# Kernel optimization log

Measured on AMD Instinct MI355X. Metric: run time of the kernel, lower is better.

## Reference

```python
"""Hybrid decoder trunk: 4 layers of parallel head-group token mixing + SwiGLU FFN.

Each layer: RMSNorm -> one combined input projection whose columns are split among
four mixers (chunked causal gMLP spatial gating, multi-scale causal pooling,
sliding-window GQA with attention sinks + shared T5 relative bias, stick-breaking
attention) -> per-mixer output RMSNorm -> concat -> one output projection -> residual;
then RMSNorm -> SwiGLU FFN -> residual. Final RMSNorm.

Input  x: (BATCH, SEQ, D_MODEL) float32. Output: (BATCH, SEQ, D_MODEL).
"""
import math
import jax, jax.numpy as jnp
from jax import lax

D_MODEL = 1024
BATCH = 16
SEQ = 2048
DEPTH = 4

HEAD_DIM = 64
N_MIXERS = 4
GROUP_WIDTH = D_MODEL // N_MIXERS
GROUP_HEADS = GROUP_WIDTH // HEAD_DIM
CHUNK = 128
POOL_WINDOWS = (2, 4, 8, 16)
POOL_GROUPS = len(POOL_WINDOWS)
POOL_GROUP_DIM = GROUP_WIDTH // POOL_GROUPS
WINDOW = 128
SWA_Q_HEADS = GROUP_HEADS
SWA_KV_HEADS = 2
SWA_GROUP = SWA_Q_HEADS // SWA_KV_HEADS
SB_HEADS = GROUP_HEADS
SB_BLOCK = 128
N_BUCKETS = 32
MAX_DISTANCE = 128
D_FF = ((8 * D_MODEL // 3 + 255) // 256) * 256
EPS = 1e-6

IN_SIZES = (GROUP_WIDTH, GROUP_WIDTH, GROUP_WIDTH,
            GROUP_WIDTH, SWA_KV_HEADS * HEAD_DIM, SWA_KV_HEADS * HEAD_DIM,
            GROUP_WIDTH, GROUP_WIDTH, GROUP_WIDTH)
D_IN = sum(IN_SIZES)


def _split_points():
    pts, acc = [], 0
    for s in IN_SIZES[:-1]:
        acc += s
        pts.append(acc)
    return pts


def _rmsnorm(x, g):
    xf = x.astype(jnp.float32)
    y = xf * lax.rsqrt(jnp.mean(xf * xf, axis=-1, keepdims=True) + EPS)
    return (y * g.astype(jnp.float32)).astype(x.dtype)


def _layernorm_noaffine(x):
    xf = x.astype(jnp.float32)
    mu = jnp.mean(xf, axis=-1, keepdims=True)
    xc = xf - mu
    y = xc * lax.rsqrt(jnp.mean(xc * xc, axis=-1, keepdims=True) + EPS)
    return y.astype(x.dtype)


def _chunked_sgu(u, v, w_s, b_s):
    """gMLP spatial gating unit inside 128-position chunks, causal.
    u, v: (B,S,GW); w_s: (H,CHUNK,CHUNK); b_s: (H,CHUNK)."""
    B, S, _ = u.shape
    nc = S // CHUNK
    u = jax.nn.gelu(u)
    v = _layernorm_noaffine(jax.nn.gelu(v).reshape(B, nc, CHUNK, GROUP_HEADS, HEAD_DIM))
    causal = jnp.tril(jnp.ones((CHUNK, CHUNK), w_s.dtype))
    w = w_s * causal[None]
    mix = jnp.einsum('hts,bnshd->bnthd', w, v) + b_s.T[None, None, :, :, None]
    return u * mix.reshape(B, S, GROUP_WIDTH)


def _multiscale_pool(p, w_pool, scale):
    """Trailing-window mean (windows 2,4,8,16 per channel group) minus the token,
    per-group linear map, per-channel scale. p: (B,S,GW)."""
    B, S, _ = p.shape
    pg = p.reshape(B, S, POOL_GROUPS, POOL_GROUP_DIM)
    csum = jnp.cumsum(pg.astype(jnp.float32), axis=1)
    csum = jnp.pad(csum, ((0, 0), (1, 0), (0, 0), (0, 0)))
    t = jnp.arange(S)[:, None]
    win = jnp.array(POOL_WINDOWS, jnp.int32)[None, :]
    start = jnp.maximum(t + 1 - win, 0)
    gidx = jnp.arange(POOL_GROUPS)[None, :]
    window_sum = csum[:, 1:] - csum[:, start, gidx]
    count = (t + 1 - start).astype(jnp.float32)
    pooled = window_sum / count[None, :, :, None]
    y = pooled.astype(p.dtype) - pg
    y = jnp.einsum('bsgc,gcd->bsgd', y, w_pool)
    return y.reshape(B, S, GROUP_WIDTH) * scale


def _t5_bucket(dist):
    """Causal T5 bucketing of distance t - s >= 0 into N_BUCKETS log-spaced buckets."""
    max_exact = N_BUCKETS // 2
    df = jnp.maximum(dist, 1).astype(jnp.float32)
    large = max_exact + (jnp.log(df / max_exact) / math.log(MAX_DISTANCE / max_exact)
                         * (N_BUCKETS - max_exact)).astype(jnp.int32)
    large = jnp.minimum(large, N_BUCKETS - 1)
    return jnp.where(dist < max_exact, dist, large)


def _swa_sink_attention(q, k, v, sinks, rel_bias):
    """Sliding-window (128) GQA with per-head sink logits and T5 bias, banded blocks.
    q: (B,S,GW); k,v: (B,S,KV*HD); sinks: (Hq,); rel_bias: (N_BUCKETS,Hq)."""
    B, S, _ = q.shape
    nb = S // WINDOW
    qb = q.reshape(B, nb, WINDOW, SWA_KV_HEADS, SWA_GROUP, HEAD_DIM)
    kb = k.reshape(B, nb, WINDOW, SWA_KV_HEADS, HEAD_DIM)
    vb = v.reshape(B, nb, WINDOW, SWA_KV_HEADS, HEAD_DIM)
    pad = ((0, 0), (1, 0), (0, 0), (0, 0), (0, 0))
    k2 = jnp.concatenate([jnp.pad(kb, pad)[:, :-1], kb], axis=2)
    v2 = jnp.concatenate([jnp.pad(vb, pad)[:, :-1], vb], axis=2)
    logits = jnp.einsum('bnqhgd,bnkhd->bnhgqk', qb, k2,
                        preferred_element_type=jnp.float32) * (HEAD_DIM ** -0.5)
    dist = (jnp.arange(WINDOW)[:, None] + WINDOW) - jnp.arange(2 * WINDOW)[None, :]
    in_window = (dist >= 0) & (dist < WINDOW)
    bias = rel_bias.astype(jnp.float32)[_t5_bucket(jnp.clip(dist, 0, WINDOW - 1))]
    bias = bias.transpose(2, 0, 1).reshape(SWA_KV_HEADS, SWA_GROUP, WINDOW, 2 * WINDOW)
    not_pad = (jnp.arange(nb)[:, None] > 0) | (jnp.arange(2 * WINDOW)[None, :] >= WINDOW)
    mask = in_window[None] & not_pad[:, None, :]
    logits = jnp.where(mask[None, :, None, None], logits + bias, -1e30)
    sink = jnp.broadcast_to(sinks.astype(jnp.float32).reshape(SWA_KV_HEADS, SWA_GROUP, 1, 1),
                            logits.shape[:-1] + (1,))
    probs = jax.nn.softmax(jnp.concatenate([logits, sink], axis=-1), axis=-1)[..., :-1]
    out = jnp.einsum('bnhgqk,bnkhd->bnqhgd', probs.astype(v.dtype), v2)
    return out.reshape(B, S, GROUP_WIDTH)


def _stick_breaking_attention(q, k, v):
    """Strictly causal stick-breaking attention, swept in 128-query blocks.
    A[t,s] = sigmoid(z_ts) * prod_{s<j<t} (1 - sigmoid(z_tj)), in log space.
    q,k,v: (B,S,GW)."""
    B, S, _ = q.shape
    nb = S // SB_BLOCK
    kh = k.reshape(B, S, SB_HEADS, HEAD_DIM)
    vh = v.reshape(B, S, SB_HEADS, HEAD_DIM)
    qb = q.reshape(B, nb, SB_BLOCK, SB_HEADS, HEAD_DIM).transpose(1, 0, 2, 3, 4)
    key_pos = jnp.arange(S)
    scale = HEAD_DIM ** -0.5

    def block(args):
        qblk, n = args
        z = jnp.einsum('bqhd,bkhd->bhqk', qblk, kh,
                       preferred_element_type=jnp.float32) * scale
        q_pos = n * SB_BLOCK + jnp.arange(SB_BLOCK)
        causal = key_pos[None, :] < q_pos[:, None]
        log_1m = jnp.where(causal, jax.nn.log_sigmoid(-z), 0.0)
        tail = lax.cumsum(log_1m, axis=3, reverse=True) - log_1m
        w = jnp.where(causal, jnp.exp(jax.nn.log_sigmoid(z) + tail), 0.0)
        return jnp.einsum('bhqk,bkhd->bqhd', w.astype(v.dtype), vh)

    out = lax.map(block, (qb, jnp.arange(nb)))
    return out.transpose(1, 0, 2, 3, 4).reshape(B, S, GROUP_WIDTH)


def setup_inputs(seed: int = 0) -> dict:
    key = jax.random.key(seed)
    ks = jax.random.split(key, 16)
    f32 = jnp.float32
    nrm = lambda k, shape, s: jax.random.normal(k, shape, f32) * s
    return {
        "x": jax.random.normal(ks[0], (BATCH, SEQ, D_MODEL), f32),
        "w_in": nrm(ks[1], (DEPTH, D_MODEL, D_IN), D_MODEL ** -0.5),
        "w_out": nrm(ks[2], (DEPTH, D_MODEL, D_MODEL), D_MODEL ** -0.5),
        "sgu_w": nrm(ks[3], (DEPTH, GROUP_HEADS, CHUNK, CHUNK), CHUNK ** -0.5),
        "sgu_b": 1.0 + nrm(ks[4], (DEPTH, GROUP_HEADS, CHUNK), 0.02),
        "pool_w": nrm(ks[5], (DEPTH, POOL_GROUPS, POOL_GROUP_DIM, POOL_GROUP_DIM), POOL_GROUP_DIM ** -0.5),
        "pool_scale": 1.0 + nrm(ks[6], (DEPTH, GROUP_WIDTH), 0.02),
        "swa_sinks": nrm(ks[7], (DEPTH, SWA_Q_HEADS), 1.0),
        "rel_bias": nrm(ks[8], (N_BUCKETS, SWA_Q_HEADS), 0.5),
        "mix_out_gain": 1.0 + nrm(ks[9], (DEPTH, D_MODEL), 0.02),
        "norm_mix": 1.0 + nrm(ks[10], (DEPTH, D_MODEL), 0.02),
        "norm_ffn": 1.0 + nrm(ks[11], (DEPTH, D_MODEL), 0.02),
        "w_gate_up": nrm(ks[12], (DEPTH, D_MODEL, 2 * D_FF), D_MODEL ** -0.5),
        "w_down": nrm(ks[13], (DEPTH, D_FF, D_MODEL), D_FF ** -0.5),
        "norm_final": 1.0 + nrm(ks[14], (D_MODEL,), 0.02),
    }


def reference(x, w_in, w_out, sgu_w, sgu_b, pool_w, pool_scale, swa_sinks, rel_bias,
              mix_out_gain, norm_mix, norm_ffn, w_gate_up, w_down, norm_final):
    B, S, _ = x.shape
    splits = _split_points()
    for l in range(DEPTH):
        h = _rmsnorm(x, norm_mix[l])
        proj = h @ w_in[l]
        a_u, a_v, b_in, c_q, c_k, c_v, d_q, d_k, d_v = jnp.split(proj, splits, axis=-1)
        y_a = _chunked_sgu(a_u, a_v, sgu_w[l], sgu_b[l])
        y_b = _multiscale_pool(b_in, pool_w[l], pool_scale[l])
        y_c = _swa_sink_attention(c_q, c_k, c_v, swa_sinks[l], rel_bias)
        y_d = _stick_breaking_attention(d_q, d_k, d_v)
        ycat = jnp.stack([y_a, y_b, y_c, y_d], axis=2)
        ycat = _rmsnorm(ycat, mix_out_gain[l].reshape(N_MIXERS, GROUP_WIDTH))
        x = x + ycat.reshape(B, S, D_MODEL) @ w_out[l]
        h = _rmsnorm(x, norm_ffn[l])
        gate, up = jnp.split(h @ w_gate_up[l], 2, axis=-1)
        x = x + (jax.nn.silu(gate) * up) @ w_down[l]
    return _rmsnorm(x, norm_final)
```

## Files before the change

### kernel.hip

```cpp
#include <hip/hip_runtime.h>
#include <hip/hip_cooperative_groups.h>
#include <cstdio>
#include <cstdint>
namespace cg = cooperative_groups;
namespace pg8 {
#define PG8_LAS __attribute__((address_space(3)))
typedef unsigned short bf16_t;
typedef short bf16x8 __attribute__((ext_vector_type(8)));
typedef float f32x4 __attribute__((ext_vector_type(4)));
typedef unsigned u32x4 __attribute__((ext_vector_type(4)));
constexpr int BM = 256, BK = 64, HALF = 128, HTB = HALF * BK * 2  , STAGE_BYTES = 8 * HTB, NXCD = 8, WGM = 8;

__host__ __device__ __forceinline__ int lds_byte(int r, int c) { const int st = (r >> 4) * 2 + (c >> 5), rr = r & 15, cc = c & 31, ob = rr * 64 + cc * 2; return st * 1024 + (ob ^ (((ob >> 9) & 1) << 5)); }
__host__ __device__ __forceinline__ void stage_rc(int b, int& R, int& C) { const int st = b / 1024, sb = b % 1024, swz = sb ^ (((sb >> 9) & 1) << 5); R = (st >> 1) * 16 + swz / 64; C = (st & 1) * 32 + (swz % 64) / 2; }
__host__ __device__ __forceinline__ int perm32(int rho) { const int n = rho >> 4, i = rho & 15; return 8 * (i >> 2) + 4 * n + (i & 3); }

struct Unit { int pm, pn; };
struct Gemm { const bf16_t* A; const bf16_t* Bt; int M, N, K; };

struct StaticOrder {
    int nM, nN, nwg, G, c;
    __host__ __device__ void init(int M, int N, int G_, int c_) { nM = M / BM; nN = N / BM; nwg = nM * nN; G = G_; c = c_; }
    __host__ __device__ bool next(int i, Unit& u) const {
        const long L = (long)i * G + c; if (L >= nwg) return false;
// ... 225 lines not shown
            for (int m = 0; m < 4; ++m) { const int row = row0 + ai * HALF + m * 16; const size_t off = (size_t)row * DM + col0; float q = 0.f;
#pragma unroll
                for (int bj = 0; bj < 2; ++bj) { f32x4 r0, r1;
                    if (xin32) { r0 = *(const f32x4*)(xin32 + off + bj * HALF); r1 = *(const f32x4*)(xin32 + off + bj * HALF + 4); }
                    else { const u32x4 t = *(const u32x4*)(xb + off + bj * HALF); r0 = (f32x4){bflo(t.x), bfhi(t.x), bflo(t.y), bfhi(t.y)}; r1 = (f32x4){bflo(t.z), bfhi(t.z), bflo(t.w), bfhi(t.w)}; }
                    const f32x4 v0 = r0 + acc[ai][bj][m][0], v1 = r1 + acc[ai][bj][m][1];
                    q += ssq4(v0) + ssq4(v1);
                    if (xout32) { *(f32x4*)(xout32 + off + bj * HALF) = v0; *(f32x4*)(xout32 + off + bj * HALF + 4) = v1; }
                    else { u32x4 w; w.x = pk2(v0[0], v0[1]); w.y = pk2(v0[2], v0[3]); w.z = pk2(v1[0], v1[1]); w.w = pk2(v1[2], v1[3]); *(u32x4*)(xb + off + bj * HALF) = w; } }
                q += __shfl_xor(q, 16); q += __shfl_xor(q, 32);
                if (fq == 0) P[(ai * HALF + wr * 64 + m * 16 + fr) * 4 + wc] = q;
                if (m & 1) CFENCE(); }
        asm volatile("s_waitcnt lgkmcnt(0)" ::: "memory"); __builtin_amdgcn_s_barrier(); asm volatile("" ::: "memory");
        const int t = wr * 256 + wc * 64 + fq * 16 + fr;
        if (t < 256) { const f32x4 pp = *(const LAS f32x4*)(P + t * 4); ss[(size_t)(u.pm * BM + t) * 4 + u.pn] = (pp.x + pp.y) + (pp.z + pp.w); }
    }
};
}

__device__ __forceinline__ void transpose_item(const float* W, int K, int N, bf16_t* WT, const float* gain, int mode, LAS float* scr, int item, int lane) {
    const int nblk = N / 32, kb = item / nblk, nb = item % nblk, k0 = 64 * kb, n0 = 32 * nb;
    const int c = lane & 7;
    f32x4 g0 = {1.f, 1.f, 1.f, 1.f}, g1 = {1.f, 1.f, 1.f, 1.f};
    if (gain) { g0 = *(const f32x4*)(gain + k0 + 8 * c); g1 = *(const f32x4*)(gain + k0 + 8 * c + 4); }
    const float* src = W + (size_t)(k0 + (lane >> 5)) * N + n0 + (lane & 31);
    float v[32];
#pragma unroll
    for (int i = 0; i < 32; ++i) v[i] = __builtin_nontemporal_load(src + (size_t)(2 * i) * N);
#pragma unroll
    for (int i = 0; i < 32; ++i) scr[(2 * i + (lane >> 5)) * 33 + (lane & 31)] = v[i];
    LDSWAIT();
#pragma unroll
    for (int j = 0; j < 4; ++j) { const int n = (lane >> 3) + 8 * j, gn = n0 + n; const LAS float* s = scr + (8 * c) * 33 + n;
        float cs = 1.0f; int row = gn;
        if (mode == 1) { if ((gn >= 768 && gn < 1024) || (gn >= 1280 && gn < 1536)) cs = 0.125f; }
        if (mode == 2) { const int jj = gn < DFF ? gn : gn - DFF; row = 256 * (jj >> 7) + (jj & 127) + (gn < DFF ? 0 : 128); }
        u32x4 o; o.x = pk2(s[0 * 33] * g0[0] * cs, s[1 * 33] * g0[1] * cs); o.y = pk2(s[2 * 33] * g0[2] * cs, s[3 * 33] * g0[3] * cs); o.z = pk2(s[4 * 33] * g1[0] * cs, s[5 * 33] * g1[1] * cs); o.w = pk2(s[6 * 33] * g1[2] * cs, s[7 * 33] * g1[3] * cs);
        *(u32x4*)(WT + (size_t)row * K + k0 + 8 * c) = o; }
    LDSWAIT();
}
__device__ __forceinline__ float wave_sum(float v) {
#pragma unroll
    for (int o = 1; o < 64; o <<= 1) v += __shfl_xor(v, o);
    return v;
}

struct Params {
    const float *x, *w_in, *w_out, *sgu_w, *sgu_b, *pool_w, *pool_scale, *swa_sinks, *rel_bias, *mix_out_gain, *norm_mix, *norm_ffn, *w_gate_up, *w_down, *norm_final;
    float* out; unsigned char* ws;
};


__device__ __forceinline__ void st4(bf16_t* p, const f32x4 y) { u32x2 o; o.x = pk2(y[0], y[1]); o.y = pk2(y[2], y[3]); *(u32x2*)p = o; }
__device__ __forceinline__ void rescale4(bf16_t* p, float rs) {
    const unsigned long long v = __hip_atomic_load((unsigned long long*)p, __ATOMIC_RELAXED, __HIP_MEMORY_SCOPE_AGENT); const unsigned lo = (unsigned)v, hi = (unsigned)(v >> 32);
    u32x2 o; o.x = pk2(bflo(lo) * rs, bfhi(lo) * rs); o.y = pk2(bflo(hi) * rs, bfhi(hi) * rs); *(u32x2*)p = o;
}
#define VMWAIT() asm volatile("s_waitcnt vmcnt(0)" ::: "memory")

__device__ __forceinline__ void mixer_A(LAS unsigned char* L, const bf16_t* proj, const bf16_t* sguw, const float* sgub, bf16_t* ycat, int b, int ch, int tid, int lane, int w) {
    constexpr int VTS = 136;
    LAS bf16_t* VT = (LAS bf16_t*)L;
    const size_t row0 = (size_t)b * SEQ + ch * 128;
    {
        const int tok = tid >> 2, h = tid & 3;
        const bf16_t* src = proj + (row0 + tok) * DIN + 256 + h * 64;
        float v[64]; float s = 0.f;
#pragma unroll
        for (int i = 0; i < 8; ++i) { const u32x4 t = *(const u32x4*)(src + 8 * i);
            v[8 * i + 0] = bflo(t.x); v[8 * i + 1] = bfhi(t.x); v[8 * i + 2] = bflo(t.y); v[8 * i + 3] = bfhi(t.y); v[8 * i + 4] = bflo(t.z); v[8 * i + 5] = bfhi(t.z); v[8 * i + 6] = bflo(t.w); v[8 * i + 7] = bfhi(t.w); }
#pragma unroll
        for (int i = 0; i < 64; ++i) s += v[i];
        const float mean = s * (1.0f / 64.0f); float s2 = 0.f;
#pragma unroll
        for (int i = 0; i < 64; ++i) { v[i] -= mean; s2 += v[i] * v[i]; }
        const float rstd = rsqrtf(s2 * (1.0f / 64.0f) + EPS);
        LAS bf16_t* dst = VT + (h * 64) * VTS + tok;
#pragma unroll
        for (int i = 0; i < 64; ++i) dst[i * VTS] = f2bf(v[i] * rstd);
    }
    __syncthreads();
    const int c = lane & 15, q = lane >> 4, wv = tid >> 6;
    const int nks = (w >> 1) + 1;
    const size_t trow = row0 + 16 * wv + c; float ssq = 0.f;
    bf16_t* yrow = ycat + trow * DM + 0 + 4 * q;
    const bf16_t* urow = proj + trow * DIN + 4 * q;
    const LAS bf16_t* vbase = VT + c * VTS + 8 * q;
    const bf16_t* wbase = sguw + (size_t)(16 * wv + c) * 128 + 8 * q;
#pragma unroll 1
    for (int h = 0; h < 4; ++h) {
        f32x4 acc[4];
#pragma unroll
        for (int n = 0; n < 4; ++n) acc[n] = (f32x4){0.f, 0.f, 0.f, 0.f};
#pragma unroll
        for (int ks = 0; ks < 4; ++ks) if (ks < nks) {
            const bf16x8 bfrag = *(const bf16x8*)(wbase + h * 128 * 128 + 32 * ks);
#pragma unroll
            for (int n = 0; n < 4; ++n) { const bf16x8 a = *(const LAS bf16x8*)(vbase + (h * 64 + 16 * n) * VTS + 32 * ks); acc[n] = MFMA16(a, bfrag, acc[n]); }
        }
        const float bias = sgub[h * 128 + 16 * wv + c];
#pragma unroll
        for (int n = 0; n < 4; ++n) { const u32x2 uu = *(const u32x2*)(urow + h * 64 + 16 * n);
            f32x4 y; y[0] = bflo(uu.x) * (acc[n][0] + bias); y[1] = bfhi(uu.x) * (acc[n][1] + bias); y[2] = bflo(uu.y) * (acc[n][2] + bias); y[3] = bfhi(uu.y) * (acc[n][3] + bias);
            ssq += ssq4(y); st4(yrow + h * 64 + 16 * n, y); }
    }
    ssq += __shfl_xor(ssq, 16); ssq += __shfl_xor(ssq, 32);
    const float rs = rsqrtf(ssq * (1.0f / 256.0f) + EPS);
    VMWAIT();
#pragma unroll 4
    for (int i = 0; i < 16; ++i) rescale4(yrow + 16 * i, rs);
}

__device__ __forceinline__ void mixer_B(LAS unsigned char* L, const bf16_t* proj, const bf16_t* pwt, const float* pscale, bf16_t* ycat, int b, int ch, int tid, int lane, int w) {
    constexpr int YS = 264;
    LAS bf16_t* Y = (LAS bf16_t*)L;
    const size_t row0 = (size_t)b * SEQ + ch * 128;
    {
        const int tok = tid >> 2, g = tid & 3; const int win = 2 << g; const int tseq = ch * 128 + tok; const int cnt = (tseq + 1 < win) ? (tseq + 1) : win;
        const float inv = 1.0f / (float)cnt;
#pragma unroll 1
        for (int hf = 0; hf < 2; ++hf) {
            const bf16_t* src = proj + (row0 + tok) * DIN + 512 + g * 64 + hf * 32;
            float p0[32], s[32];
#pragma unroll
            for (int i = 0; i < 4; ++i) { const u32x4 t = *(const u32x4*)(src + 8 * i);
                p0[8 * i + 0] = bflo(t.x); p0[8 * i + 1] = bfhi(t.x); p0[8 * i + 2] = bflo(t.y); p0[8 * i + 3] = bfhi(t.y); p0[8 * i + 4] = bflo(t.z); p0[8 * i + 5] = bfhi(t.z); p0[8 * i + 6] = bflo(t.w); p0[8 * i + 7] = bfhi(t.w); }
#pragma unroll
            for (int i = 0; i < 32; ++i) s[i] = p0[i];
#pragma unroll 1
            for (int j = 1; j < cnt; ++j) { const bf16_t* sj = src - (size_t)j * DIN;
#pragma unroll
                for (int i = 0; i < 4; ++i) { const u32x4 t = *(const u32x4*)(sj + 8 * i);
                    s[8 * i + 0] += bflo(t.x); s[8 * i + 1] += bfhi(t.x); s[8 * i + 2] += bflo(t.y); s[8 * i + 3] += bfhi(t.y); s[8 * i + 4] += bflo(t.z); s[8 * i + 5] += bfhi(t.z); s[8 * i + 6] += bflo(t.w); s[8 * i + 7] += bfhi(t.w); } }
#pragma unroll
            for (int i = 0; i < 4; ++i) { u32x4 o; o.x = pk2(s[8 * i + 0] * inv - p0[8 * i + 0], s[8 * i + 1] * inv - p0[8 * i + 1]); o.y = pk2(s[8 * i + 2] * inv - p0[8 * i + 2], s[8 * i + 3] * inv - p0[8 * i + 3]);
                o.z = pk2(s[8 * i + 4] * inv - p0[8 * i + 4], s[8 * i + 5] * inv - p0[8 * i + 5]); o.w = pk2(s[8 * i + 6] * inv - p0[8 * i + 6], s[8 * i + 7] * inv - p0[8 * i + 7]);
                *(LAS u32x4*)(Y + tok * YS + g * 64 + hf * 32 + 8 * i) = o; }
        }
    }
    __syncthreads();
    const int c = lane & 15, q = lane >> 4, wv = tid >> 6;
    const size_t trow = row0 + 16 * wv + c; float ssq = 0.f;
    bf16_t* yrow = ycat + trow * DM + 256 + 4 * q;
    const LAS bf16_t* ybase = Y + (16 * wv + c) * YS + 8 * q;
    const bf16_t* pbase = pwt + (size_t)c * 64 + 8 * q;
#pragma unroll 1
    for (int g = 0; g < 4; ++g) {
        f32x4 acc[4];
#pragma unroll
        for (int n = 0; n < 4; ++n) acc[n] = (f32x4){0.f, 0.f, 0.f, 0.f};
#pragma unroll
        for (int ks = 0; ks < 2; ++ks) { const bf16x8 bfrag = *(const LAS bf16x8*)(ybase + g * 64 + 32 * ks);
#pragma unroll
            for (int n = 0; n < 4; ++n) { const bf16x8 a = *(const bf16x8*)(pbase + (g * 64 + 16 * n) * 64 + 32 * ks); acc[n] = MFMA16(a, bfrag, acc[n]); } }
#pragma unroll
        for (int n = 0; n < 4; ++n) { const f32x4 sc = *(const f32x4*)(pscale + g * 64 + 16 * n + 4 * q); const f32x4 y = acc[n] * sc; ssq += ssq4(y); st4(yrow + g * 64 + 16 * n, y); }
    }
    ssq += __shfl_xor(ssq, 16); ssq += __shfl_xor(ssq, 32);
    const float rs = rsqrtf(ssq * (1.0f / 256.0f) + EPS);
    VMWAIT();
#pragma unroll 4
    for (int i = 0; i < 16; ++i) rescale4(yrow + 16 * i, rs);
}

__device__ __forceinline__ void mixer_C(LAS unsigned char* L, const bf16_t* proj, const float* sinks, const float* rel_bias, bf16_t* ycat, int b, int qb, int tid, int lane, int w) {
    constexpr int KS = 72, VS = 280, SS = 164;
    const int wv = tid >> 6;
    LAS bf16_t* KL = (LAS bf16_t*)L;
    LAS bf16_t* VT = (LAS bf16_t*)(L + 36864);
    LAS float* S = (LAS float*)(L + 72704) + wv * 16 * SS;
    LAS float* BT = (LAS float*)(L + 156672);
    const size_t row0 = (size_t)b * SEQ + qb * 128;
    {
        const int j = tid >> 7, dist = tid & 127; int bucket = dist;
        if (dist >= 16) { const int lg = 16 + (int)(__logf((float)dist * (1.0f / 16.0f)) / 2.0794415416798357f * 16.0f); bucket = lg < 31 ? lg : 31; }
        BT[j * 128 + dist] = rel_bias[bucket * 4 + j];
    }
    const int c = lane & 15, q = lane >> 4;
    const size_t trow = row0 + 16 * wv + c; float ssq = 0.f;
    bf16_t* yrow = ycat + trow * DM + 512 + 4 * q;
    const LAS bf16_t* kbase = KL + (16 * wv + c) * KS + 8 * q;
    const LAS bf16_t* vbase = VT + c * VS + 16 * wv + 8 * q;
    LAS float* swr = S + c * SS + 4 * q;
    const LAS bf16_t* wrd = (const LAS bf16_t*)(S + c * SS) + 8 * q;
    const int row = lane >> 2, seg = lane & 3;
    LAS float* srd = S + row * SS + 40 * seg;
#pragma unroll 1
    for (int kvh = 0; kvh < 2; ++kvh) {
        __syncthreads();
        {
            const int key = tid >> 1, half = tid & 1; const bool okk = (qb > 0) || (key >= 128);
            const bf16_t* ksrc = proj + (row0 - 128 + key) * DIN + 1024 + kvh * 64 + half * 32;
            const bf16_t* vsrc = ksrc + 128;
            LAS bf16_t* vdst = VT + (half * 32) * VS + key;
#pragma unroll
            for (int i = 0; i < 4; ++i) { u32x4 kk = {0u, 0u, 0u, 0u}, vv = {0u, 0u, 0u, 0u};
                if (okk) { kk = *(const u32x4*)(ksrc + 8 * i); vv = *(const u32x4*)(vsrc + 8 * i); }
                *(LAS u32x4*)(KL + key * KS + half * 32 + 8 * i) = kk;
                vdst[(8 * i + 0) * VS] = (bf16_t)(vv.x & 0xffffu); vdst[(8 * i + 1) * VS] = (bf16_t)(vv.x >> 16); vdst[(8 * i + 2) * VS] = (bf16_t)(vv.y & 0xffffu); vdst[(8 * i + 3) * VS] = (bf16_t)(vv.y >> 16);
                vdst[(8 * i + 4) * VS] = (bf16_t)(vv.z & 0xffffu); vdst[(8 * i + 5) * VS] = (bf16_t)(vv.z >> 16); vdst[(8 * i + 6) * VS] = (bf16_t)(vv.w & 0xffffu); vdst[(8 * i + 7) * VS] = (bf16_t)(vv.w >> 16); }
            if (tid < 64) {
#pragma unroll
                for (int i = 0; i < 3; ++i) *(LAS u32x4*)(VT + tid * VS + 256 + 8 * i) = (u32x4){0u, 0u, 0u, 0u}; }
        }
        __syncthreads();
#pragma unroll 1
        for (int g = 0; g < 2; ++g) { const int j = 2 * kvh + g;
            bf16x8 qf[2];
#pragma unroll
            for (int ks = 0; ks < 2; ++ks) qf[ks] = *(const bf16x8*)(proj + trow * DIN + 768 + j * 64 + 32 * ks + 8 * q);
#pragma unroll
            for (int kti = 0; kti < 9; ++kti) { f32x4 s = {0.f, 0.f, 0.f, 0.f};
#pragma unroll
                for (int ks = 0; ks < 2; ++ks) { const bf16x8 a = *(const LAS bf16x8*)(kbase + 16 * kti * KS + 32 * ks); s = MFMA16(a, qf[ks], s); }
                *(LAS f32x4*)(swr + 16 * kti) = s; }
            LDSWAIT();
            { const float sink = sinks[j]; const LAS float* bt = BT + j * 128;
                int zz; asm volatile("v_mov_b32 %0, 0" : "=v"(zz));
                const int rowz = row + zz; const int klo = (qb > 0) ? (rowz + 1) : max(rowz + 1, 128 - 16 * w), khi = rowz + 128;
                float lg[40]; float mx = sink;
#pragma unroll
                for (int i4 = 0; i4 < 10; ++i4) { const f32x4 sv = *(const LAS f32x4*)(srd + 4 * i4);
#pragma unroll
                    for (int e = 0; e < 4; ++e) { const int kl = 40 * seg + 4 * i4 + e; const int dist = 128 + rowz - kl; const bool valid = (unsigned)(kl - klo) <= (unsigned)(khi - klo);
                        const int dcl = dist & 127; const float bb = bt[dcl];
                        const float v = valid ? (sv[e] + bb) : -1e30f; lg[4 * i4 + e] = v; mx = fmaxf(mx, v); } }
                mx = fmaxf(mx, __shfl_xor(mx, 1)); mx = fmaxf(mx, __shfl_xor(mx, 2));
                float sum = 0.f;
#pragma unroll
                for (int i = 0; i < 40; ++i) { const float p = (lg[i] > -1e29f) ? fexp(lg[i] - mx) : 0.f; lg[i] = p; sum += p; }
                sum += __shfl_xor(sum, 1); sum += __shfl_xor(sum, 2);
                const float inv = 1.0f / (sum + fexp(sink - mx));
                LDSWAIT();
                LAS bf16_t* Wr = (LAS bf16_t*)(S + row * SS) + 40 * seg;
#pragma unroll
                for (int i8 = 0; i8 < 5; ++i8) { u32x4 o; o.x = pk2(lg[8 * i8 + 0] * inv, lg[8 * i8 + 1] * inv); o.y = pk2(lg[8 * i8 + 2] * inv, lg[8 * i8 + 3] * inv); o.z = pk2(lg[8 * i8 + 4] * inv, lg[8 * i8 + 5] * inv); o.w = pk2(lg[8 * i8 + 6] * inv, lg[8 * i8 + 7] * inv);
                    *(LAS u32x4*)(Wr + 8 * i8) = o; }
            }
            LDSWAIT();
            f32x4 acc[4];
#pragma unroll
            for (int n = 0; n < 4; ++n) acc[n] = (f32x4){0.f, 0.f, 0.f, 0.f};
#pragma unroll
            for (int ks = 0; ks < 5; ++ks) { const bf16x8 bfrag = *(const LAS bf16x8*)(wrd + 32 * ks);
#pragma unroll
                for (int n = 0; n < 4; ++n) { const bf16x8 a = *(const LAS bf16x8*)(vbase + 16 * n * VS + 32 * ks); acc[n] = MFMA16(a, bfrag, acc[n]); } }
            LDSWAIT();
#pragma unroll
            for (int n = 0; n < 4; ++n) { ssq += ssq4(acc[n]); st4(yrow + j * 64 + 16 * n, acc[n]); }
        }
    }
    ssq += __shfl_xor(ssq, 16); ssq += __shfl_xor(ssq, 32);
    const float rs = rsqrtf(ssq * (1.0f / 256.0f) + EPS);
    VMWAIT();
#pragma unroll 4
    for (int i = 0; i < 16; ++i) rescale4(yrow + 16 * i, rs);
}

__device__ __forceinline__ void mixer_D(LAS unsigned char* L, const bf16_t* proj, bf16_t* ycat, int b, int qb64, int tid, int lane, int w) {
    constexpr int KS = 264, VS = 72, SS = 68, WS = 72;
    const int wv = tid >> 6;
    LAS bf16_t* KL = (LAS bf16_t*)L;
    LAS bf16_t* VT = (LAS bf16_t*)(L + 33792);
    LAS float* S = (LAS float*)(L + 70656) + wv * 16 * SS;
    LAS bf16_t* Wl = (LAS bf16_t*)(L + 105472) + wv * 16 * WS;
    LAS float* RED = (LAS float*)(L + 123904);
    volatile LAS unsigned* FLG = (volatile LAS unsigned*)(L + 124416);
    const int rg = wv & 3, hp = wv >> 2, c = lane & 15, q = lane >> 4;
    const size_t seq0 = (size_t)b * SEQ; const size_t trow = seq0 + qb64 * 64 + 16 * rg + c;
    bf16x8 qf[2][2];
#pragma unroll
    for (int hh = 0; hh < 2; ++hh)
#pragma unroll
        for (int ks = 0; ks < 2; ++ks) qf[hh][ks] = *(const bf16x8*)(proj + trow * DIN + 1280 + (2 * hp + hh) * 64 + 32 * ks + 8 * q);
    f32x4 acc[2][4];
#pragma unroll
    for (int hh = 0; hh < 2; ++hh)
#pragma unroll
        for (int n = 0; n < 4; ++n) acc[hh][n] = (f32x4){0.f, 0.f, 0.f, 0.f};
    float carry[2] = {0.f, 0.f};
    const int srow = lane >> 2, seg = lane & 3, qloc = 16 * rg + srow;
    const LAS bf16_t* kbase = KL + c * KS + hp * 128 + 8 * q;
    const LAS bf16_t* vbase = VT + (hp * 128 + c) * VS + 8 * q;
    LAS float* swr = S + c * SS + 4 * q;
    const LAS float* srd = S + srow * SS + 16 * seg;
    LAS bf16_t* wwr = Wl + srow * WS + 16 * seg;
    const LAS bf16_t* wrd = Wl + c * WS + 8 * q;
    const int skey = tid >> 3, spart = tid & 7;
    const bf16_t* ksrc0 = proj + (seq0 + skey) * DIN + 1536 + spart * 32;
    LAS bf16_t* kdst = KL + skey * KS + spart * 32;
    LAS bf16_t* vdst = VT + (spart * 32) * VS + skey;
    if (tid < 2) FLG[tid] = 0u;
    int it = 0;
#pragma unroll 1
    for (int kt = qb64; kt >= 0; --kt, ++it) {
        __syncthreads();
        if (it > 0 && FLG[(it - 1) & 1] == 0u) break;
        {
            const bf16_t* ksrc = ksrc0 + (size_t)kt * 64 * DIN;
            const bf16_t* vsrc = ksrc + 256;
#pragma unroll
            for (int i = 0; i < 4; ++i) { const u32x4 kk = *(const u32x4*)(ksrc + 8 * i), vv = *(const u32x4*)(vsrc + 8 * i);
                *(LAS u32x4*)(kdst + 8 * i) = kk;
                vdst[(8 * i + 0) * VS] = (bf16_t)(vv.x & 0xffffu); vdst[(8 * i + 1) * VS] = (bf16_t)(vv.x >> 16); vdst[(8 * i + 2) * VS] = (bf16_t)(vv.y & 0xffffu); vdst[(8 * i + 3) * VS] = (bf16_t)(vv.y >> 16);
                vdst[(8 * i + 4) * VS] = (bf16_t)(vv.z & 0xffffu); vdst[(8 * i + 5) * VS] = (bf16_t)(vv.z >> 16); vdst[(8 * i + 6) * VS] = (bf16_t)(vv.w & 0xffffu); vdst[(8 * i + 7) * VS] = (bf16_t)(vv.w >> 16); }
        }
        __syncthreads();
        if (tid == 0) FLG[(it + 1) & 1] = 0u;
        const bool diag = (kt == qb64);
#pragma unroll
        for (int hh = 0; hh < 2; ++hh) {
#pragma unroll
            for (int kti = 0; kti < 4; ++kti) { f32x4 s = {0.f, 0.f, 0.f, 0.f};
#pragma unroll
                for (int ks = 0; ks < 2; ++ks) { const bf16x8 a = *(const LAS bf16x8*)(kbase + 16 * kti * KS + hh * 64 + 32 * ks); s = MFMA16(a, qf[hh][ks], s); }
                *(LAS f32x4*)(swr + 16 * kti) = s; }
            LDSWAIT();
            {
                float z[16], cs[16];
#pragma unroll
                for (int i4 = 0; i4 < 4; ++i4) { const f32x4 sv = *(const LAS f32x4*)(srd + 4 * i4); z[4 * i4 + 0] = sv[0]; z[4 * i4 + 1] = sv[1]; z[4 * i4 + 2] = sv[2]; z[4 * i4 + 3] = sv[3]; }
                float run = 0.f;
#pragma unroll
                for (int i = 15; i >= 0; --i) { const bool valid = !diag || (16 * seg + i < qloc);
                    const float zz = z[i]; const float e = fexp(-fabsf(zz)); const float sp = fmaxf(zz, 0.f) + __logf(1.0f + e);
                    run += valid ? sp : 0.f; cs[i] = run; }
                const int lb = lane & ~3;
                const float t0 = __shfl(run, lb + 0), t1 = __shfl(run, lb + 1), t2 = __shfl(run, lb + 2), t3 = __shfl(run, lb + 3);
                const float off = carry[hh] + (seg < 1 ? t1 : 0.f) + (seg < 2 ? t2 : 0.f) + (seg < 3 ? t3 : 0.f);
                carry[hh] += (t0 + t1) + (t2 + t3);
                float wvv[16];
#pragma unroll
                for (int i = 0; i < 16; ++i) { const bool valid = !diag || (16 * seg + i < qloc); wvv[i] = valid ? fexp(z[i] - (off + cs[i])) : 0.f; }
                u32x4 o0, o1; o0.x = pk2(wvv[0], wvv[1]); o0.y = pk2(wvv[2], wvv[3]); o0.z = pk2(wvv[4], wvv[5]); o0.w = pk2(wvv[6], wvv[7]); o1.x = pk2(wvv[8], wvv[9]); o1.y = pk2(wvv[10], wvv[11]); o1.z = pk2(wvv[12], wvv[13]); o1.w = pk2(wvv[14], wvv[15]);
                *(LAS u32x4*)(wwr) = o0; *(LAS u32x4*)(wwr + 8) = o1;
            }
            LDSWAIT();
#pragma unroll
            for (int ks = 0; ks < 2; ++ks) { const bf16x8 bfrag = *(const LAS bf16x8*)(wrd + 32 * ks);
#pragma unroll
                for (int n = 0; n < 4; ++n) { const bf16x8 a = *(const LAS bf16x8*)(vbase + (hh * 64 + 16 * n) * VS + 32 * ks); acc[hh][n] = MFMA16(a, bfrag, acc[hh][n]); } }
            LDSWAIT();
        }
        if (__builtin_amdgcn_ballot_w64(fminf(carry[0], carry[1]) < 32.0f) != 0ull) { if (lane == 0) FLG[it & 1] = 1u; }
    }
    float ssq = 0.f;
#pragma unroll
    for (int hh = 0; hh < 2; ++hh)
#pragma unroll
        for (int n = 0; n < 4; ++n) ssq += ssq4(acc[hh][n]);
    ssq += __shfl_xor(ssq, 16); ssq += __shfl_xor(ssq, 32);
    __syncthreads();
    if (q == 0) RED[(16 * rg + c) * 2 + hp] = ssq;
    __syncthreads();
    const float tot = RED[(16 * rg + c) * 2 + 0] + RED[(16 * rg + c) * 2 + 1];
    const float rs = rsqrtf(tot * (1.0f / 256.0f) + EPS);
    bf16_t* yrow = ycat + trow * DM + 768 + hp * 128 + 4 * q;
#pragma unroll
    for (int hh = 0; hh < 2; ++hh)
#pragma unroll
        for (int n = 0; n < 4; ++n) st4(yrow + hh * 64 + 16 * n, acc[hh][n] * rs);
}

#define XB_TMO      128
#define XB_XCNT(j)  (256  + 64 * (j))
#define XB_XSUB(j)  (1280 + 64 * (j))
#define XB_XGEN(j)  (2304 + 64 * (j))
#define XB_TOP      3328
#define XB_TOPGEN   3392
#define XCD_BAR_WORDS 3456
#define XB_SPIN_CAP (1u << 18)

__device__ __forceinline__ unsigned xb_ld(unsigned* p)              { return __hip_atomic_load(p, __ATOMIC_RELAXED, __HIP_MEMORY_SCOPE_AGENT); }
__device__ __forceinline__ unsigned xb_add(unsigned* p, unsigned v) { return __hip_atomic_fetch_add(p, v, __ATOMIC_RELAXED, __HIP_MEMORY_SCOPE_AGENT); }
__device__ __forceinline__ unsigned xb_xcc_id() { return (unsigned)__builtin_amdgcn_s_getreg((3 << 11) | 20) & 0xFu; }
#define XB_SPIN(cond, bar) do { unsigned _sp = 0; while (cond) { __builtin_amdgcn_s_sleep(1); \
    if ((++_sp & 255u) == 0u) { if (xb_ld(&(bar)[XB_TMO])) break; if (_sp > XB_SPIN_CAP) { atomicAdd(&(bar)[XB_TMO], 1u); break; } } } } while (0)

struct XcdBarrier {
    unsigned* bar; unsigned x;
    volatile LAS unsigned* st;
};

__device__ __forceinline__ XcdBarrier xcd_barrier_post(unsigned* bar, volatile LAS unsigned* st) {
    XcdBarrier b; b.bar = bar; b.x = xb_xcc_id(); b.st = st;
    if (threadIdx.x == 0) (void)xb_add(&bar[XB_XCNT(b.x)], 1u);
    return b;
}
__device__ __forceinline__ void xcd_barrier_complete(unsigned* bar, unsigned x, unsigned& nloc, unsigned& nx) {
    const unsigned G = gridDim.x * gridDim.y * gridDim.z;
    unsigned sum, cnt, mine, sp = 0u;
    for (;;) {
        sum = 0u; cnt = 0u; mine = 0u;
#pragma unroll
// ... 180 lines not shown
```

Baseline: 3.713 ms.

## Use ds_read_tr for V operands, register prefetch, and keep mixer outputs in registers

V tiles in mixers A, C and D are now stored row-major in LDS with vector stores, and the transposed MFMA operands are read with ds_read_tr16_b64, replacing scalar transposed LDS writes. Mixer outputs stay in registers until the RMS scale is known, so the global read-back and rescale pass is gone. Mixer B stages its pooling window in LDS instead of re-reading global memory per tap. Mixer C/D K/V and weight loads are prefetched into registers to overlap with compute. The cost is higher register pressure, which could lower occupancy, and a larger LDS footprint.

```diff
diff --git a/kernel.hip b/kernel.hip
--- a/kernel.hip
+++ b/kernel.hip
@@ -301,16 +301,30 @@
 
 
 __device__ __forceinline__ void st4(bf16_t* p, const f32x4 y) { u32x2 o; o.x = pk2(y[0], y[1]); o.y = pk2(y[2], y[3]); *(u32x2*)p = o; }
-__device__ __forceinline__ void rescale4(bf16_t* p, float rs) {
-    const unsigned long long v = __hip_atomic_load((unsigned long long*)p, __ATOMIC_RELAXED, __HIP_MEMORY_SCOPE_AGENT); const unsigned lo = (unsigned)v, hi = (unsigned)(v >> 32);
-    u32x2 o; o.x = pk2(bflo(lo) * rs, bfhi(lo) * rs); o.y = pk2(bflo(hi) * rs, bfhi(hi) * rs); *(u32x2*)p = o;
-}
 #define VMWAIT() asm volatile("s_waitcnt vmcnt(0)" ::: "memory")
+typedef short v4i16_t __attribute__((ext_vector_type(4)));
+__device__ __forceinline__ bf16x8 tr_frag(const LAS bf16_t* p, int rows4) {
+    const v4i16_t lo = __builtin_amdgcn_ds_read_tr16_b64_v4i16((LAS v4i16_t*)p);
+    const v4i16_t hi = __builtin_amdgcn_ds_read_tr16_b64_v4i16((LAS v4i16_t*)(p + rows4));
+    return (bf16x8){lo[0], lo[1], lo[2], lo[3], hi[0], hi[1], hi[2], hi[3]};
+}
 
 __device__ __forceinline__ void mixer_A(LAS unsigned char* L, const bf16_t* proj, const bf16_t* sguw, const float* sgub, bf16_t* ycat, int b, int ch, int tid, int lane, int w) {
-    constexpr int VTS = 136;
-    LAS bf16_t* VT = (LAS bf16_t*)L;
+    constexpr int VS = 264;
+    LAS bf16_t* VL = (LAS bf16_t*)L;
     const size_t row0 = (size_t)b * SEQ + ch * 128;
+    const int c = lane & 15, q = lane >> 4, wv = tid >> 6;
+    const int nks = (w >> 1) + 1;
+    const size_t trow = row0 + 16 * wv + c;
+    const bf16_t* wbase = sguw + (size_t)(16 * wv + c) * 128 + 8 * q;
+    const bf16_t* urow = proj + trow * DIN + 4 * q;
+    bf16x8 bw[4][4]; u32x2 uu[4][4]; float bias[4];
+#pragma unroll
+    for (int h = 0; h < 4; ++h) { bias[h] = sgub[h * 128 + 16 * wv + c];
+#pragma unroll
+        for (int ks = 0; ks < 4; ++ks) if (ks < nks) bw[h][ks] = *(const bf16x8*)(wbase + h * 128 * 128 + 32 * ks);
+#pragma unroll
+        for (int n = 0; n < 4; ++n) uu[h][n] = *(const u32x2*)(urow + h * 64 + 16 * n); }
     {
         const int tok = tid >> 2, h = tid & 3;
         const bf16_t* src = proj + (row0 + tok) * DIN + 256 + h * 64;
@@ -324,62 +338,67 @@
 #pragma unroll
         for (int i = 0; i < 64; ++i) { v[i] -= mean; s2 += v[i] * v[i]; }
         const float rstd = rsqrtf(s2 * (1.0f / 64.0f) + EPS);
-        LAS bf16_t* dst = VT + (h * 64) * VTS + tok;
-#pragma unroll
-        for (int i = 0; i < 64; ++i) dst[i * VTS] = f2bf(v[i] * rstd);
+        LAS bf16_t* dst = VL + tok * VS + h * 64;
+#pragma unroll
+        for (int i = 0; i < 8; ++i) { u32x4 o; o.x = pk2(v[8 * i + 0] * rstd, v[8 * i + 1] * rstd); o.y = pk2(v[8 * i + 2] * rstd, v[8 * i + 3] * rstd); o.z = pk2(v[8 * i + 4] * rstd, v[8 * i + 5] * rstd); o.w = pk2(v[8 * i + 6] * rstd, v[8 * i + 7] * rstd);
+            *(LAS u32x4*)(dst + 8 * i) = o; }
     }
     __syncthreads();
-    const int c = lane & 15, q = lane >> 4, wv = tid >> 6;
-    const int nks = (w >> 1) + 1;
-    const size_t trow = row0 + 16 * wv + c; float ssq = 0.f;
-    bf16_t* yrow = ycat + trow * DM + 0 + 4 * q;
-    const bf16_t* urow = proj + trow * DIN + 4 * q;
-    const LAS bf16_t* vbase = VT + c * VTS + 8 * q;
-    const bf16_t* wbase = sguw + (size_t)(16 * wv + c) * 128 + 8 * q;
-#pragma unroll 1
+    const LAS bf16_t* vbase = VL + (8 * q + (c >> 2)) * VS + 4 * (c & 3);
+    f32x4 yv[4][4]; float ssq = 0.f;
+#pragma unroll
     for (int h = 0; h < 4; ++h) {
-        f32x4 acc[4];
-#pragma unroll
-        for (int n = 0; n < 4; ++n) acc[n] = (f32x4){0.f, 0.f, 0.f, 0.f};
+#pragma unroll
+        for (int n = 0; n < 4; ++n) yv[h][n] = (f32x4){0.f, 0.f, 0.f, 0.f};
 #pragma unroll
         for (int ks = 0; ks < 4; ++ks) if (ks < nks) {
-            const bf16x8 bfrag = *(const bf16x8*)(wbase + h * 128 * 128 + 32 * ks);
-#pragma unroll
-            for (int n = 0; n < 4; ++n) { const bf16x8 a = *(const LAS bf16x8*)(vbase + (h * 64 + 16 * n) * VTS + 32 * ks); acc[n] = MFMA16(a, bfrag, acc[n]); }
+#pragma unroll
+            for (int n = 0; n < 4; ++n) { const bf16x8 a = tr_frag(vbase + 32 * ks * VS + h * 64 + 16 * n, 4 * VS); yv[h][n] = MFMA16(a, bw[h][ks], yv[h][n]); }
         }
-        const float bias = sgub[h * 128 + 16 * wv + c];
-#pragma unroll
-        for (int n = 0; n < 4; ++n) { const u32x2 uu = *(const u32x2*)(urow + h * 64 + 16 * n);
-            f32x4 y; y[0] = bflo(uu.x) * (acc[n][0] + bias); y[1] = bfhi(uu.x) * (acc[n][1] + bias); y[2] = bflo(uu.y) * (acc[n][2] + bias); y[3] = bfhi(uu.y) * (acc[n][3] + bias);
-            ssq += ssq4(y); st4(yrow + h * 64 + 16 * n, y); }
+#pragma unroll
+        for (int n = 0; n < 4; ++n) { const u32x2 u2 = uu[h][n];
+            f32x4 y; y[0] = bflo(u2.x) * (yv[h][n][0] + bias[h]); y[1] = bfhi(u2.x) * (yv[h][n][1] + bias[h]); y[2] = bflo(u2.y) * (yv[h][n][2] + bias[h]); y[3] = bfhi(u2.y) * (yv[h][n][3] + bias[h]);
+            yv[h][n] = y; ssq += ssq4(y); }
     }
     ssq += __shfl_xor(ssq, 16); ssq += __shfl_xor(ssq, 32);
     const float rs = rsqrtf(ssq * (1.0f / 256.0f) + EPS);
-    VMWAIT();
-#pragma unroll 4
-    for (int i = 0; i < 16; ++i) rescale4(yrow + 16 * i, rs);
+    bf16_t* yrow = ycat + trow * DM + 0 + 4 * q;
+#pragma unroll
+    for (int h = 0; h < 4; ++h)
+#pragma unroll
+        for (int n = 0; n < 4; ++n) st4(yrow + h * 64 + 16 * n, yv[h][n] * rs);
 }
 
 __device__ __forceinline__ void mixer_B(LAS unsigned char* L, const bf16_t* proj, const bf16_t* pwt, const float* pscale, bf16_t* ycat, int b, int ch, int tid, int lane, int w) {
     constexpr int YS = 264;
-    LAS bf16_t* Y = (LAS bf16_t*)L;
+    LAS bf16_t* PL = (LAS bf16_t*)L;
+    LAS bf16_t* Y = (LAS bf16_t*)(L + 76032);
     const size_t row0 = (size_t)b * SEQ + ch * 128;
+    {
+        u32x4 t[9];
+#pragma unroll
+        for (int i = 0; i < 9; ++i) { const int id = tid + 512 * i, r = id >> 5, cc = id & 31; t[i] = (u32x4){0u, 0u, 0u, 0u};
+            if (id < 143 * 32 && (ch > 0 || r >= 15)) t[i] = *(const u32x4*)(proj + (row0 - 15 + r) * DIN + 512 + 8 * cc); }
+#pragma unroll
+        for (int i = 0; i < 9; ++i) { const int id = tid + 512 * i, r = id >> 5, cc = id & 31; if (id < 143 * 32) *(LAS u32x4*)(PL + r * YS + 8 * cc) = t[i]; }
+    }
+    __syncthreads();
     {
         const int tok = tid >> 2, g = tid & 3; const int win = 2 << g; const int tseq = ch * 128 + tok; const int cnt = (tseq + 1 < win) ? (tseq + 1) : win;
         const float inv = 1.0f / (float)cnt;
 #pragma unroll 1
         for (int hf = 0; hf < 2; ++hf) {
-            const bf16_t* src = proj + (row0 + tok) * DIN + 512 + g * 64 + hf * 32;
+            const LAS bf16_t* src = PL + (tok + 15) * YS + g * 64 + hf * 32;
             float p0[32], s[32];
 #pragma unroll
-            for (int i = 0; i < 4; ++i) { const u32x4 t = *(const u32x4*)(src + 8 * i);
+            for (int i = 0; i < 4; ++i) { const u32x4 t = *(const LAS u32x4*)(src + 8 * i);
                 p0[8 * i + 0] = bflo(t.x); p0[8 * i + 1] = bfhi(t.x); p0[8 * i + 2] = bflo(t.y); p0[8 * i + 3] = bfhi(t.y); p0[8 * i + 4] = bflo(t.z); p0[8 * i + 5] = bfhi(t.z); p0[8 * i + 6] = bflo(t.w); p0[8 * i + 7] = bfhi(t.w); }
 #pragma unroll
             for (int i = 0; i < 32; ++i) s[i] = p0[i];
 #pragma unroll 1
-            for (int j = 1; j < cnt; ++j) { const bf16_t* sj = src - (size_t)j * DIN;
-#pragma unroll
-                for (int i = 0; i < 4; ++i) { const u32x4 t = *(const u32x4*)(sj + 8 * i);
+            for (int j = 1; j < cnt; ++j) { const LAS bf16_t* sj = src - j * YS;
+#pragma unroll
+                for (int i = 0; i < 4; ++i) { const u32x4 t = *(const LAS u32x4*)(sj + 8 * i);
                     s[8 * i + 0] += bflo(t.x); s[8 * i + 1] += bfhi(t.x); s[8 * i + 2] += bflo(t.y); s[8 * i + 3] += bfhi(t.y); s[8 * i + 4] += bflo(t.z); s[8 * i + 5] += bfhi(t.z); s[8 * i + 6] += bflo(t.w); s[8 * i + 7] += bfhi(t.w); } }
 #pragma unroll
             for (int i = 0; i < 4; ++i) { u32x4 o; o.x = pk2(s[8 * i + 0] * inv - p0[8 * i + 0], s[8 * i + 1] * inv - p0[8 * i + 1]); o.y = pk2(s[8 * i + 2] * inv - p0[8 * i + 2], s[8 * i + 3] * inv - p0[8 * i + 3]);
@@ -390,78 +409,77 @@
     __syncthreads();
     const int c = lane & 15, q = lane >> 4, wv = tid >> 6;
     const size_t trow = row0 + 16 * wv + c; float ssq = 0.f;
-    bf16_t* yrow = ycat + trow * DM + 256 + 4 * q;
     const LAS bf16_t* ybase = Y + (16 * wv + c) * YS + 8 * q;
     const bf16_t* pbase = pwt + (size_t)c * 64 + 8 * q;
-#pragma unroll 1
+    f32x4 yv[4][4];
+#pragma unroll
     for (int g = 0; g < 4; ++g) {
-        f32x4 acc[4];
-#pragma unroll
-        for (int n = 0; n < 4; ++n) acc[n] = (f32x4){0.f, 0.f, 0.f, 0.f};
+#pragma unroll
+        for (int n = 0; n < 4; ++n) yv[g][n] = (f32x4){0.f, 0.f, 0.f, 0.f};
 #pragma unroll
         for (int ks = 0; ks < 2; ++ks) { const bf16x8 bfrag = *(const LAS bf16x8*)(ybase + g * 64 + 32 * ks);
 #pragma unroll
-            for (int n = 0; n < 4; ++n) { const bf16x8 a = *(const bf16x8*)(pbase + (g * 64 + 16 * n) * 64 + 32 * ks); acc[n] = MFMA16(a, bfrag, acc[n]); } }
-#pragma unroll
-        for (int n = 0; n < 4; ++n) { const f32x4 sc = *(const f32x4*)(pscale + g * 64 + 16 * n + 4 * q); const f32x4 y = acc[n] * sc; ssq += ssq4(y); st4(yrow + g * 64 + 16 * n, y); }
+            for (int n = 0; n < 4; ++n) { const bf16x8 a = *(const bf16x8*)(pbase + (g * 64 + 16 * n) * 64 + 32 * ks); yv[g][n] = MFMA16(a, bfrag, yv[g][n]); } }
+#pragma unroll
+        for (int n = 0; n < 4; ++n) { const f32x4 sc = *(const f32x4*)(pscale + g * 64 + 16 * n + 4 * q); yv[g][n] = yv[g][n] * sc; ssq += ssq4(yv[g][n]); }
     }
     ssq += __shfl_xor(ssq, 16); ssq += __shfl_xor(ssq, 32);
     const float rs = rsqrtf(ssq * (1.0f / 256.0f) + EPS);
-    VMWAIT();
-#pragma unroll 4
-    for (int i = 0; i < 16; ++i) rescale4(yrow + 16 * i, rs);
+    bf16_t* yrow = ycat + trow * DM + 256 + 4 * q;
+#pragma unroll
+    for (int g = 0; g < 4; ++g)
+#pragma unroll
+        for (int n = 0; n < 4; ++n) st4(yrow + g * 64 + 16 * n, yv[g][n] * rs);
 }
 
 __device__ __forceinline__ void mixer_C(LAS unsigned char* L, const bf16_t* proj, const float* sinks, const float* rel_bias, bf16_t* ycat, int b, int qb, int tid, int lane, int w) {
-    constexpr int KS = 72, VS = 280, SS = 164;
+    constexpr int KS = 72, SS = 164;
     const int wv = tid >> 6;
     LAS bf16_t* KL = (LAS bf16_t*)L;
-    LAS bf16_t* VT = (LAS bf16_t*)(L + 36864);
-    LAS float* S = (LAS float*)(L + 72704) + wv * 16 * SS;
-    LAS float* BT = (LAS float*)(L + 156672);
+    LAS bf16_t* VL = (LAS bf16_t*)(L + 36864);
+    LAS float* S = (LAS float*)(L + 76032) + wv * 16 * SS;
+    LAS float* BT = (LAS float*)(L + 160000);
     const size_t row0 = (size_t)b * SEQ + qb * 128;
+    const int c = lane & 15, q = lane >> 4;
+    const size_t trow = row0 + 16 * wv + c;
+    const int skey = tid >> 1, shalf = tid & 1; const bool okk = (qb > 0) || (skey >= 128);
+    const bf16_t* ksrc = proj + (row0 - 128 + skey) * DIN + 1024 + shalf * 32;
+    u32x4 kr[4], vr[4];
+#pragma unroll
+    for (int i = 0; i < 4; ++i) { kr[i] = (u32x4){0u, 0u, 0u, 0u}; vr[i] = (u32x4){0u, 0u, 0u, 0u}; if (okk) { kr[i] = *(const u32x4*)(ksrc + 8 * i); vr[i] = *(const u32x4*)(ksrc + 128 + 8 * i); } }
+    bf16x8 qf[4][2];
+#pragma unroll
+    for (int j = 0; j < 4; ++j)
+#pragma unroll
+        for (int ks = 0; ks < 2; ++ks) qf[j][ks] = *(const bf16x8*)(proj + trow * DIN + 768 + j * 64 + 32 * ks + 8 * q);
     {
         const int j = tid >> 7, dist = tid & 127; int bucket = dist;
         if (dist >= 16) { const int lg = 16 + (int)(__logf((float)dist * (1.0f / 16.0f)) / 2.0794415416798357f * 16.0f); bucket = lg < 31 ? lg : 31; }
         BT[j * 128 + dist] = rel_bias[bucket * 4 + j];
-    }
-    const int c = lane & 15, q = lane >> 4;
-    const size_t trow = row0 + 16 * wv + c; float ssq = 0.f;
-    bf16_t* yrow = ycat + trow * DM + 512 + 4 * q;
+        if (tid < 144) *(LAS u32x4*)(VL + 256 * KS + 8 * tid) = (u32x4){0u, 0u, 0u, 0u};
+    }
     const LAS bf16_t* kbase = KL + (16 * wv + c) * KS + 8 * q;
-    const LAS bf16_t* vbase = VT + c * VS + 16 * wv + 8 * q;
+    const LAS bf16_t* vbase = VL + (16 * wv + 8 * q + (c >> 2)) * KS + 4 * (c & 3);
     LAS float* swr = S + c * SS + 4 * q;
     const LAS bf16_t* wrd = (const LAS bf16_t*)(S + c * SS) + 8 * q;
     const int row = lane >> 2, seg = lane & 3;
     LAS float* srd = S + row * SS + 40 * seg;
-#pragma unroll 1
+    f32x4 yv[4][4]; float ssq = 0.f;
+#pragma unroll
     for (int kvh = 0; kvh < 2; ++kvh) {
+        if (kvh) __syncthreads();
+#pragma unroll
+        for (int i = 0; i < 4; ++i) { *(LAS u32x4*)(KL + skey * KS + shalf * 32 + 8 * i) = kr[i]; *(LAS u32x4*)(VL + skey * KS + shalf * 32 + 8 * i) = vr[i]; }
         __syncthreads();
-        {
-            const int key = tid >> 1, half = tid & 1; const bool okk = (qb > 0) || (key >= 128);
-            const bf16_t* ksrc = proj + (row0 - 128 + key) * DIN + 1024 + kvh * 64 + half * 32;
-            const bf16_t* vsrc = ksrc + 128;
-            LAS bf16_t* vdst = VT + (half * 32) * VS + key;
-#pragma unroll
-            for (int i = 0; i < 4; ++i) { u32x4 kk = {0u, 0u, 0u, 0u}, vv = {0u, 0u, 0u, 0u};
-                if (okk) { kk = *(const u32x4*)(ksrc + 8 * i); vv = *(const u32x4*)(vsrc + 8 * i); }
-                *(LAS u32x4*)(KL + key * KS + half * 32 + 8 * i) = kk;
-                vdst[(8 * i + 0) * VS] = (bf16_t)(vv.x & 0xffffu); vdst[(8 * i + 1) * VS] = (bf16_t)(vv.x >> 16); vdst[(8 * i + 2) * VS] = (bf16_t)(vv.y & 0xffffu); vdst[(8 * i + 3) * VS] = (bf16_t)(vv.y >> 16);
-                vdst[(8 * i + 4) * VS] = (bf16_t)(vv.z & 0xffffu); vdst[(8 * i + 5) * VS] = (bf16_t)(vv.z >> 16); vdst[(8 * i + 6) * VS] = (bf16_t)(vv.w & 0xffffu); vdst[(8 * i + 7) * VS] = (bf16_t)(vv.w >> 16); }
-            if (tid < 64) {
-#pragma unroll
-                for (int i = 0; i < 3; ++i) *(LAS u32x4*)(VT + tid * VS + 256 + 8 * i) = (u32x4){0u, 0u, 0u, 0u}; }
-        }
-        __syncthreads();
-#pragma unroll 1
+        if (kvh == 0 && okk) {
+#pragma unroll
+            for (int i = 0; i < 4; ++i) { kr[i] = *(const u32x4*)(ksrc + 64 + 8 * i); vr[i] = *(const u32x4*)(ksrc + 64 + 128 + 8 * i); } }
+#pragma unroll
         for (int g = 0; g < 2; ++g) { const int j = 2 * kvh + g;
-            bf16x8 qf[2];
-#pragma unroll
-            for (int ks = 0; ks < 2; ++ks) qf[ks] = *(const bf16x8*)(proj + trow * DIN + 768 + j * 64 + 32 * ks + 8 * q);
 #pragma unroll
             for (int kti = 0; kti < 9; ++kti) { f32x4 s = {0.f, 0.f, 0.f, 0.f};
 #pragma unroll
-                for (int ks = 0; ks < 2; ++ks) { const bf16x8 a = *(const LAS bf16x8*)(kbase + 16 * kti * KS + 32 * ks); s = MFMA16(a, qf[ks], s); }
+                for (int ks = 0; ks < 2; ++ks) { const bf16x8 a = *(const LAS bf16x8*)(kbase + 16 * kti * KS + 32 * ks); s = MFMA16(a, qf[j][ks], s); }
                 *(LAS f32x4*)(swr + 16 * kti) = s; }
             LDSWAIT();
             { const float sink = sinks[j]; const LAS float* bt = BT + j * 128;
@@ -487,36 +505,45 @@
                     *(LAS u32x4*)(Wr + 8 * i8) = o; }
             }
             LDSWAIT();
-            f32x4 acc[4];
-#pragma unroll
-            for (int n = 0; n < 4; ++n) acc[n] = (f32x4){0.f, 0.f, 0.f, 0.f};
+#pragma unroll
+            for (int n = 0; n < 4; ++n) yv[j][n] = (f32x4){0.f, 0.f, 0.f, 0.f};
 #pragma unroll
             for (int ks = 0; ks < 5; ++ks) { const bf16x8 bfrag = *(const LAS bf16x8*)(wrd + 32 * ks);
 #pragma unroll
-                for (int n = 0; n < 4; ++n) { const bf16x8 a = *(const LAS bf16x8*)(vbase + 16 * n * VS + 32 * ks); acc[n] = MFMA16(a, bfrag, acc[n]); } }
+                for (int n = 0; n < 4; ++n) { const bf16x8 a = tr_frag(vbase + 32 * ks * KS + 16 * n, 4 * KS); yv[j][n] = MFMA16(a, bfrag, yv[j][n]); } }
             LDSWAIT();
 #pragma unroll
-            for (int n = 0; n < 4; ++n) { ssq += ssq4(acc[n]); st4(yrow + j * 64 + 16 * n, acc[n]); }
+            for (int n = 0; n < 4; ++n) ssq += ssq4(yv[j][n]);
         }
     }
     ssq += __shfl_xor(ssq, 16); ssq += __shfl_xor(ssq, 32);
     const float rs = rsqrtf(ssq * (1.0f / 256.0f) + EPS);
-    VMWAIT();
-#pragma unroll 4
-    for (int i = 0; i < 16; ++i) rescale4(yrow + 16 * i, rs);
+    bf16_t* yrow = ycat + trow * DM + 512 + 4 * q;
+#pragma unroll
+    for (int j = 0; j < 4; ++j)
+#pragma unroll
+        for (int n = 0; n < 4; ++n) st4(yrow + j * 64 + 16 * n, yv[j][n] * rs);
 }
 
 __device__ __forceinline__ void mixer_D(LAS unsigned char* L, const bf16_t* proj, bf16_t* ycat, int b, int qb64, int tid, int lane, int w) {
-    constexpr int KS = 264, VS = 72, SS = 68, WS = 72;
+    constexpr int KS = 264, SS = 68, WS = 72;
     const int wv = tid >> 6;
     LAS bf16_t* KL = (LAS bf16_t*)L;
-    LAS bf16_t* VT = (LAS bf16_t*)(L + 33792);
-    LAS float* S = (LAS float*)(L + 70656) + wv * 16 * SS;
-    LAS bf16_t* Wl = (LAS bf16_t*)(L + 105472) + wv * 16 * WS;
-    LAS float* RED = (LAS float*)(L + 123904);
-    volatile LAS unsigned* FLG = (volatile LAS unsigned*)(L + 124416);
+    LAS bf16_t* VL = (LAS bf16_t*)(L + 33792);
+    LAS float* S = (LAS float*)(L + 67584) + wv * 16 * SS;
+    LAS bf16_t* Wl = (LAS bf16_t*)(L + 102400) + wv * 16 * WS;
+    LAS float* RED = (LAS float*)(L + 120832);
+    volatile LAS unsigned* FLG = (volatile LAS unsigned*)(L + 121344);
     const int rg = wv & 3, hp = wv >> 2, c = lane & 15, q = lane >> 4;
     const size_t seq0 = (size_t)b * SEQ; const size_t trow = seq0 + qb64 * 64 + 16 * rg + c;
+    const int skey = tid >> 3, spart = tid & 7;
+    const bf16_t* ksrc0 = proj + (seq0 + skey) * DIN + 1536 + spart * 32;
+    LAS bf16_t* kdst = KL + skey * KS + spart * 32;
+    LAS bf16_t* vdst = VL + skey * KS + spart * 32;
+    u32x4 kr[4], vr[4];
+    { const bf16_t* ksrc = ksrc0 + (size_t)qb64 * 64 * DIN;
+#pragma unroll
+        for (int i = 0; i < 4; ++i) { kr[i] = *(const u32x4*)(ksrc + 8 * i); vr[i] = *(const u32x4*)(ksrc + 256 + 8 * i); } }
     bf16x8 qf[2][2];
 #pragma unroll
     for (int hh = 0; hh < 2; ++hh)
@@ -530,32 +557,25 @@
     float carry[2] = {0.f, 0.f};
     const int srow = lane >> 2, seg = lane & 3, qloc = 16 * rg + srow;
     const LAS bf16_t* kbase = KL + c * KS + hp * 128 + 8 * q;
-    const LAS bf16_t* vbase = VT + (hp * 128 + c) * VS + 8 * q;
+    const LAS bf16_t* vbase = VL + (8 * q + (c >> 2)) * KS + hp * 128 + 4 * (c & 3);
     LAS float* swr = S + c * SS + 4 * q;
     const LAS float* srd = S + srow * SS + 16 * seg;
     LAS bf16_t* wwr = Wl + srow * WS + 16 * seg;
     const LAS bf16_t* wrd = Wl + c * WS + 8 * q;
-    const int skey = tid >> 3, spart = tid & 7;
-    const bf16_t* ksrc0 = proj + (seq0 + skey) * DIN + 1536 + spart * 32;
-    LAS bf16_t* kdst = KL + skey * KS + spart * 32;
-    LAS bf16_t* vdst = VT + (spart * 32) * VS + skey;
     if (tid < 2) FLG[tid] = 0u;
     int it = 0;
 #pragma unroll 1
     for (int kt = qb64; kt >= 0; --kt, ++it) {
         __syncthreads();
         if (it > 0 && FLG[(it - 1) & 1] == 0u) break;
-        {
-            const bf16_t* ksrc = ksrc0 + (size_t)kt * 64 * DIN;
-            const bf16_t* vsrc = ksrc + 256;
-#pragma unroll
-            for (int i = 0; i < 4; ++i) { const u32x4 kk = *(const u32x4*)(ksrc + 8 * i), vv = *(const u32x4*)(vsrc + 8 * i);
-                *(LAS u32x4*)(kdst + 8 * i) = kk;
-                vdst[(8 * i + 0) * VS] = (bf16_t)(vv.x & 0xffffu); vdst[(8 * i + 1) * VS] = (bf16_t)(vv.x >> 16); vdst[(8 * i + 2) * VS] = (bf16_t)(vv.y & 0xffffu); vdst[(8 * i + 3) * VS] = (bf16_t)(vv.y >> 16);
-                vdst[(8 * i + 4) * VS] = (bf16_t)(vv.z & 0xffffu); vdst[(8 * i + 5) * VS] = (bf16_t)(vv.z >> 16); vdst[(8 * i + 6) * VS] = (bf16_t)(vv.w & 0xffffu); vdst[(8 * i + 7) * VS] = (bf16_t)(vv.w >> 16); }
-        }
+#pragma unroll
+        for (int i = 0; i < 4; ++i) { *(LAS u32x4*)(kdst + 8 * i) = kr[i]; *(LAS u32x4*)(vdst + 8 * i) = vr[i]; }
         __syncthreads();
         if (tid == 0) FLG[(it + 1) & 1] = 0u;
+        if (kt > 0) {
+            const bf16_t* ksrc = ksrc0 + (size_t)(kt - 1) * 64 * DIN;
+#pragma unroll
+            for (int i = 0; i < 4; ++i) { kr[i] = *(const u32x4*)(ksrc + 8 * i); vr[i] = *(const u32x4*)(ksrc + 256 + 8 * i); } }
         const bool diag = (kt == qb64);
 #pragma unroll
         for (int hh = 0; hh < 2; ++hh) {
@@ -588,7 +608,7 @@
 #pragma unroll
             for (int ks = 0; ks < 2; ++ks) { const bf16x8 bfrag = *(const LAS bf16x8*)(wrd + 32 * ks);
 #pragma unroll
-                for (int n = 0; n < 4; ++n) { const bf16x8 a = *(const LAS bf16x8*)(vbase + (hh * 64 + 16 * n) * VS + 32 * ks); acc[hh][n] = MFMA16(a, bfrag, acc[hh][n]); } }
+                for (int n = 0; n < 4; ++n) { const bf16x8 a = tr_frag(vbase + 32 * ks * KS + hh * 64 + 16 * n, 4 * KS); acc[hh][n] = MFMA16(a, bfrag, acc[hh][n]); } }
             LDSWAIT();
         }
         if (__builtin_amdgcn_ballot_w64(fminf(carry[0], carry[1]) < 32.0f) != 0ull) { if (lane == 0) FLG[it & 1] = 1u; }
```

Result: faster. 3.571 ms (-3.8%).
